# Kernel tuning notes

Measured on AMD Instinct MI355X. Metric: run time of the kernel, lower is better.

The kernel has to match this reference:

```python
import math
import jax, jax.numpy as jnp
from jax import lax

D_MODEL = 1024
BATCH = 16
SEQ = 256
DEPTH = 4
DEC_BATCH = 8
DEC_SEQ = 1024
PAST_LEN = 512

GRID_W = 64
D_BRANCH = D_MODEL // 2
S5_GROUP = 16
S5_GROUPS = D_BRANCH // S5_GROUP
S5_STATE = 64
N_DIR = 2
DH = 64
N_HEADS = D_BRANCH // (2 * DH)
DV = 2 * DH
POOL_WINDOWS = (2, 4, 8, 16)
POOL_GROUP = D_BRANCH // len(POOL_WINDOWS)
D_FF = ((8 * D_MODEL // 3 + 255) // 256) * 256
N_MOD = 9
N_BRANCH = 3
IN_W = 5 * D_BRANCH + N_BRANCH * D_MODEL
SPLITS = [D_BRANCH, 2 * D_BRANCH, 3 * D_BRANCH, 4 * D_BRANCH, 5 * D_BRANCH]
ROPE_BASE = 10000.0
EPS = 1e-6
Q_BLOCK = 128
DENSE_MAX_KEYS = 2048


def rmsnorm(x, g):
    xf = x.astype(jnp.float32)
    y = xf * lax.rsqrt(jnp.mean(xf * xf, axis=-1, keepdims=True) + EPS)
    return (y * g.astype(jnp.float32)).astype(x.dtype)


def swiglu(h, w_in, w_out):
    a, b = jnp.split(h @ w_in, 2, axis=-1)
    return (jax.nn.silu(a) * b) @ w_out


def adaln(cvec, w_mod, b_mod):
    m = jax.nn.silu(cvec) @ w_mod + b_mod
    return m.reshape(cvec.shape[0], 1, N_MOD, D_MODEL)


def axial_rope_tables(L):
    rows = L // GRID_W
    row = jnp.repeat(jnp.arange(rows, dtype=jnp.float32), GRID_W)
    col = jnp.tile(jnp.arange(GRID_W, dtype=jnp.float32), rows)
    n_freq = DH // 4
    inv = ROPE_BASE ** (-jnp.arange(n_freq, dtype=jnp.float32) / n_freq)
    ar = row[:, None] * inv
    ac = col[:, None] * inv
    return jnp.cos(ar), jnp.sin(ar), jnp.cos(ac), jnp.sin(ac)


def apply_rope(x, tabs):
    cr, sr, cc, sc = [t[None, :, None, None, :].astype(x.dtype) for t in tabs]

    def rot(y, cs, sn):
        y1, y2 = jnp.split(y, 2, axis=-1)
        return jnp.concatenate([y1 * cs - y2 * sn, y2 * cs + y1 * sn], axis=-1)

    xr, xc = jnp.split(x, 2, axis=-1)
    return jnp.concatenate([rot(xr, cr, sr), rot(xc, cc, sc)], axis=-1)


def cmul(ar, ai, br, bi):
    return ar * br - ai * bi, ar * bi + ai * br


def scan_combine(e1, e2):
    a1r, a1i, b1r, b1i = e1
    a2r, a2i, b2r, b2i = e2
    ar, ai = cmul(a2r, a2i, a1r, a1i)
    br, bi = cmul(a2r, a2i, b1r, b1i)
    return ar, ai, br + b2r, bi + b2i


def s5_mixer(u, lam_re, lam_im, log_dt, b_re, b_im, c_re, c_im, d_skip, w_glu, h0):
    f32 = jnp.float32
    bsz, L, _ = u.shape
    uf = u.astype(f32).reshape(bsz, L, S5_GROUPS, S5_GROUP)
    y = uf * d_skip.astype(f32).reshape(S5_GROUPS, S5_GROUP)
    finals = []
    for d in range(N_DIR):
        lr = lam_re[d].astype(f32)
        li = lam_im[d].astype(f32)
        dt = jnp.exp(log_dt[d].astype(f32))[:, None]
        mag = jnp.exp(lr * dt)
        abr = mag * jnp.cos(li * dt)
        abi = mag * jnp.sin(li * dt)
        den = lr * lr + li * li
        nr = abr - 1.0
        kr = (nr * lr + abi * li) / den
        ki = (abi * lr - nr * li) / den
        br = b_re[d].astype(f32)
        bi = b_im[d].astype(f32)
        bbr = kr[..., None] * br - ki[..., None] * bi
        bbi = kr[..., None] * bi + ki[..., None] * br
        xr = jnp.einsum('blgc,gpc->blgp', uf, bbr)
        xi = jnp.einsum('blgc,gpc->blgp', uf, bbi)
        ar = jnp.broadcast_to(abr, xr.shape)
        ai = jnp.broadcast_to(abi, xi.shape)
        cum_r, cum_i, hr, hi = lax.associative_scan(scan_combine, (ar, ai, xr, xi), axis=1, reverse=(d == 1))
        if h0 is None:
            end = L - 1 if d == 0 else 0
            finals.append(jnp.stack([hr[:, end], hi[:, end]], axis=1))
        else:
            h0r = h0[:, d, 0].astype(f32)[:, None]
            h0i = h0[:, d, 1].astype(f32)[:, None]
            hr = hr + cum_r * h0r - cum_i * h0i
            hi = hi + cum_r * h0i + cum_i * h0r
        y = y + jnp.einsum('gcp,blgp->blgc', c_re[d].astype(f32), hr) - jnp.einsum('gcp,blgp->blgc', c_im[d].astype(f32), hi)
    y = jax.nn.gelu(y.reshape(bsz, L, D_BRANCH)).astype(u.dtype)
    y = y * jax.nn.sigmoid(y @ w_glu)
    final = jnp.stack(finals, axis=1).astype(u.dtype) if h0 is None else None
    return y, final


def diff_attention(q, keys, vals, lam, lam_init, g):
    bsz, Lq = q.shape[0], q.shape[1]
    scale = DH ** -0.5

    def attend(qb):
        s = jnp.einsum('bqhmd,bkhmd->bhmqk', qb, keys).astype(jnp.float32) * scale
        p = jax.nn.softmax(s, axis=-1)
        a = (p[:, :, 0] - lam * p[:, :, 1]).astype(vals.dtype)
        return jnp.einsum('bhqk,bkhe->bqhe', a, vals)

    if keys.shape[1] >= DENSE_MAX_KEYS:
        nb = Lq // Q_BLOCK
        qb = jnp.moveaxis(q.reshape(bsz, nb, Q_BLOCK, N_HEADS, 2, DH), 1, 0)
        o = lax.map(attend, qb)
        o = jnp.moveaxis(o, 0, 1).reshape(bsz, Lq, N_HEADS, DV)
    else:
        o = attend(q)
    o = rmsnorm(o, g) * (1.0 - lam_init)
    return o.reshape(bsz, Lq, N_HEADS * DV)


def pool_mixer(z, w_pool, scale):
    bsz, L, _ = z.shape
    zf = z.astype(jnp.float32).reshape(bsz, L, len(POOL_WINDOWS), POOL_GROUP)
    cs = jnp.concatenate([jnp.zeros_like(zf[:, :1]), jnp.cumsum(zf, axis=1)], axis=1)
    t = jnp.arange(L)
    outs = []
    for gi, w in enumerate(POOL_WINDOWS):
        lo = jnp.clip(t - w // 2, 0, L)
        hi = jnp.clip(t - w // 2 + w, 0, L)
        csg = cs[:, :, gi]
        mean = (csg[:, hi] - csg[:, lo]) / (hi - lo).astype(jnp.float32)[None, :, None]
        outs.append(mean - zf[:, :, gi])
    pooled = jnp.stack(outs, axis=2).astype(z.dtype)
    y = jnp.einsum('blgc,gcd->blgd', pooled, w_pool).reshape(bsz, L, D_BRANCH)
    return y * scale


def token_mixer(h, lp, layer_idx, ctx):
    bsz, L, _ = h.shape
    u, q, k, v, z, g = jnp.split(h @ lp['w_in'], SPLITS, axis=-1)
    q = q.reshape(bsz, L, N_HEADS, 2, DH)
    k = k.reshape(bsz, L, N_HEADS, 2, DH)
    v = v.reshape(bsz, L, N_HEADS, DV)
    f32 = jnp.float32
    lam_init = 0.8 - 0.6 * math.exp(-0.3 * layer_idx)
    lam = (jnp.exp(jnp.sum(lp['lam_q1'].astype(f32) * lp['lam_k1'].astype(f32)))
           - jnp.exp(jnp.sum(lp['lam_q2'].astype(f32) * lp['lam_k2'].astype(f32))) + lam_init)
    s5_args = (lp['lam_re'], lp['lam_im'], lp['log_dt'], lp['b_re'], lp['b_im'], lp['c_re'], lp['c_im'], lp['d_skip'], lp['w_glu'])
    if ctx is None:
        ya, s_fin = s5_mixer(u, *s5_args, None)
        yb = diff_attention(q, k, v, lam, lam_init, lp['attn_norm_g'])
        new = (k, v, s_fin)
    else:
        k_ctx, v_ctx, s_ctx = ctx
        tabs = axial_rope_tables(L)
        q = apply_rope(q, tabs)
        k = apply_rope(k, tabs)
        ya, _ = s5_mixer(u, *s5_args, s_ctx)
        yb = diff_attention(q, jnp.concatenate([k, k_ctx], axis=1), jnp.concatenate([v, v_ctx], axis=1),
                            lam, lam_init, lp['attn_norm_g'])
        new = None
    yc = pool_mixer(z, lp['w_pool'], lp['pool_scale'])
    ys = jnp.stack([ya, yb, yc], axis=2)
    gates = jax.nn.sigmoid(g.reshape(bsz, L, N_BRANCH, D_MODEL))
    merged = jnp.sum(gates * jnp.einsum('blnc,ncd->blnd', ys, lp['w_branch']), axis=2)
    return merged @ lp['w_out'], new


def trunk_layer(x, mod, lp, layer_idx, ctx):
    ng = lp['norm_g']
    n = rmsnorm(x, ng[0]) * (1.0 + mod[..., 1, :]) + mod[..., 0, :]
    x = x + 0.5 * mod[..., 2, :] * swiglu(n, lp['w_ffn_in'][0], lp['w_ffn_out'][0])
    n = rmsnorm(x, ng[1]) * (1.0 + mod[..., 4, :]) + mod[..., 3, :]
    y, new = token_mixer(n, lp, layer_idx, ctx)
    x = x + mod[..., 5, :] * y
    n = rmsnorm(x, ng[2]) * (1.0 + mod[..., 7, :]) + mod[..., 6, :]
    x = x + 0.5 * mod[..., 8, :] * swiglu(n, lp['w_ffn_in'][1], lp['w_ffn_out'][1])
    return x, new


def setup_inputs(seed: int = 0) -> dict:
    key = jax.random.key(seed)
    keys = list(jax.random.split(key, 40))
    f32 = jnp.float32

    def nrm(shape, s):
        return jax.random.normal(keys.pop(), shape, f32) * s

    G, P = S5_GROUPS, S5_STATE
    return {
        'x_prompt': nrm((BATCH, SEQ, D_MODEL), 1.0),
        'x_sample': nrm((DEC_BATCH, DEC_SEQ, D_MODEL), 1.0),
        'cache_k': nrm((DEC_BATCH, DEPTH, PAST_LEN, N_HEADS, 2, DH), 1.0),
        'cache_v': nrm((DEC_BATCH, DEPTH, PAST_LEN, N_HEADS, DV), 1.0),
        'state_ssm': nrm((DEC_BATCH, DEPTH, N_DIR, 2, G, P), 0.3),
        'c': nrm((DEC_BATCH, D_MODEL), 1.0),
        'c_ctx': nrm((D_MODEL,), 1.0),
        'norm_g': 1.0 + nrm((DEPTH, 3, D_MODEL), 0.02),
        'w_mod': nrm((DEPTH, D_MODEL, N_MOD * D_MODEL), 0.3 * D_MODEL ** -0.5),
        'b_mod': nrm((DEPTH, N_MOD * D_MODEL), 0.02),
        'w_ffn_in': nrm((DEPTH, 2, D_MODEL, 2 * D_FF), D_MODEL ** -0.5),
        'w_ffn_out': nrm((DEPTH, 2, D_FF, D_MODEL), D_FF ** -0.5),
        'w_in': nrm((DEPTH, D_MODEL, IN_W), D_MODEL ** -0.5),
        'ssm_lam_re': -0.5 + nrm((DEPTH, N_DIR, G, P), 0.01),
        'ssm_lam_im': jnp.pi * jnp.arange(P, dtype=f32) + nrm((DEPTH, N_DIR, G, P), 0.01),
        'ssm_log_dt': jax.random.uniform(keys.pop(), (DEPTH, N_DIR, G), f32, math.log(1e-3), math.log(1e-1)),
        'ssm_b_re': nrm((DEPTH, N_DIR, G, P, S5_GROUP), (2 * S5_GROUP) ** -0.5),
        'ssm_b_im': nrm((DEPTH, N_DIR, G, P, S5_GROUP), (2 * S5_GROUP) ** -0.5),
        'ssm_c_re': nrm((DEPTH, N_DIR, G, S5_GROUP, P), 0.5),
        'ssm_c_im': nrm((DEPTH, N_DIR, G, S5_GROUP, P), 0.5),
        'ssm_d': nrm((DEPTH, D_BRANCH), 0.5),
        'w_glu': nrm((DEPTH, D_BRANCH, D_BRANCH), D_BRANCH ** -0.5),
        'lam_q1': nrm((DEPTH, DH), 0.1),
        'lam_k1': nrm((DEPTH, DH), 0.1),
        'lam_q2': nrm((DEPTH, DH), 0.1),
        'lam_k2': nrm((DEPTH, DH), 0.1),
        'attn_norm_g': 1.0 + nrm((DEPTH, DV), 0.02),
        'w_pool': nrm((DEPTH, len(POOL_WINDOWS), POOL_GROUP, POOL_GROUP), POOL_GROUP ** -0.5),
        'pool_scale': 1.0 + nrm((DEPTH, D_BRANCH), 0.02),
        'w_branch': nrm((DEPTH, N_BRANCH, D_BRANCH, D_MODEL), D_BRANCH ** -0.5),
        'w_out': nrm((DEPTH, D_MODEL, D_MODEL), D_MODEL ** -0.5),
        'final_norm_g': 1.0 + nrm((D_MODEL,), 0.02),
    }


def reference(x_prompt, x_sample, cache_k, cache_v, state_ssm, c, c_ctx, norm_g, w_mod, b_mod, w_ffn_in, w_ffn_out,
              w_in, ssm_lam_re, ssm_lam_im, ssm_log_dt, ssm_b_re, ssm_b_im, ssm_c_re, ssm_c_im, ssm_d, w_glu,
              lam_q1, lam_k1, lam_q2, lam_k2, attn_norm_g, w_pool, pool_scale, w_branch, w_out, final_norm_g):
    xp = x_prompt
    xs = x_sample
    new_k, new_v, new_s = [], [], []
    for l in range(DEPTH):
        lp = dict(norm_g=norm_g[l], w_ffn_in=w_ffn_in[l], w_ffn_out=w_ffn_out[l], w_in=w_in[l],
                  lam_re=ssm_lam_re[l], lam_im=ssm_lam_im[l], log_dt=ssm_log_dt[l],
# ... rest of the reference not shown
```

## Files before the change

kernel.hip:

```cpp
#include <hip/hip_runtime.h>
#include <hip/hip_cooperative_groups.h>
#include <cstdio>
namespace cg = cooperative_groups;

#ifndef COOP
#define COOP 1
#endif

#define LAS __attribute__((address_space(3)))
#define GAS __attribute__((address_space(1)))
typedef unsigned short bf16_t;
typedef short bf16x8 __attribute__((ext_vector_type(8)));
typedef short s16x4 __attribute__((ext_vector_type(4)));
typedef float f32x2 __attribute__((ext_vector_type(2)));
typedef float f32x4 __attribute__((ext_vector_type(4)));
typedef float f32x16 __attribute__((ext_vector_type(16)));
typedef unsigned u32x4 __attribute__((ext_vector_type(4)));
typedef unsigned u32x2 __attribute__((ext_vector_type(2)));
typedef __bf16 nbf16x2 __attribute__((ext_vector_type(2)));
#define DI __device__ __forceinline__

constexpr int T_CTX = 4096, T_ALL = 12288, DM = 1024, DFF = 2816, INW = 5632, NPH = 50;
constexpr size_t OFF_X = 0;
constexpr size_t OFF_N = OFF_X + 50331648;
// ... 121 lines not shown
      const char* a2 = last ? nA : cA + (size_t)(t + 2) * kstep; const char* b2 = last ? nB : cB + (size_t)(t + 2) * kstep;
      const char* a3 = a2 + kstep; const char* b3 = b2 + kstep;
      PG8_LDB(B0, 0, 0); PG8_SCHED; PG8_LDA(At, 0, 0); PG8_STAGE(PG8_SA(1, 1), a1 + hstep, voffA);
      PG8_WAIT_L(8); PG8_BAR; PG8_WAIT_L(0); PG8_MMA(0, 0, At, B0); PG8_BAR; PG8_SCHED;
      PG8_LDB(B1, 0, 1); PG8_STAGE(PG8_SB(0, 0), b2, voffB);
      PG8_BAR; PG8_WAIT_L(0); PG8_MMA(0, 1, At, B1); PG8_BAR;
      PG8_LDA(At, 0, 1); PG8_STAGE(PG8_SA(0, 0), a2, voffA);
      PG8_BAR; PG8_WAIT_L(0); PG8_MMA(1, 0, At, B0); PG8_BAR; PG8_SCHED;
      PG8_STAGE(PG8_SB(0, 1), b2 + hstep, voffB);
      PG8_WAIT_V(6); PG8_BAR; PG8_MMA(1, 1, At, B1); PG8_BAR;
      PG8_LDB(B0, 1, 0); PG8_SCHED; PG8_LDA(At, 1, 0); PG8_STAGE(PG8_SA(0, 1), a2 + hstep, voffA);
      PG8_WAIT_L(8); PG8_BAR; PG8_WAIT_L(0); PG8_MMA(0, 0, At, B0); PG8_BAR; PG8_SCHED;
      PG8_LDB(B1, 1, 1); PG8_STAGE(PG8_SB(1, 0), b3, voffB);
      PG8_BAR; PG8_WAIT_L(0); PG8_MMA(0, 1, At, B1); PG8_BAR;
      PG8_LDA(At, 1, 1); PG8_STAGE(PG8_SA(1, 0), a3, voffA);
      PG8_BAR; PG8_WAIT_L(0); PG8_MMA(1, 0, At, B0); PG8_BAR; PG8_SCHED;
      PG8_STAGE(PG8_SB(1, 1), b3 + hstep, voffB);
      PG8_WAIT_V(6); PG8_BAR; PG8_MMA(1, 1, At, B1); PG8_BAR;
    }
    E(acc, cur, wr, wc, fr, fq);
    if (!has_next) break;
#pragma unroll
    for (int a = 0; a < 2; ++a)
#pragma unroll
      for (int b = 0; b < 2; ++b)
#pragma unroll
        for (int m = 0; m < 4; ++m)
#pragma unroll
          for (int n = 0; n < 2; ++n) acc[a][b][m][n] = (f32x4){0.f, 0.f, 0.f, 0.f};
    cur = nxt; cA = nA; cB = nB; ++ui;
  }
  PG8_WAIT_V(0);
  if (wr == 0) PG8_BAR;
  PG8_BAR;
#undef PG8_SA
#undef PG8_SB
#undef PG8_STAGE
#undef PG8_LDA
#undef PG8_LDB
#undef PG8_MMA
#undef PG8_WAIT_V
#undef PG8_WAIT_L
#undef PG8_BAR
#undef PG8_SCHED
}
}
using pg8::Unit;

typedef f32x4 AccT[2][2][4][2];
DI void st_bf4(bf16_t* p, f32x4 v) { u32x2 w; w.x = pk2(v[0], v[1]); w.y = pk2(v[2], v[3]); *(GAS u32x2*)p = w; }
DI f32x4 ld_bf4(const bf16_t* p) { const u32x2 w = *(const GAS u32x2*)p; return (f32x4){bflo(w.x), bfhi(w.x), bflo(w.y), bfhi(w.y)}; }

struct EpiSwiglu {
  bf16_t* H;
  DI void operator()(const AccT& acc, const Unit& u, int wr, int wc, int fr, int fq) const {
    const int row0 = u.pm * 256 + wr * 64 + fr, col0 = u.pn * 128 + wc * 32 + 4 * fq;
#pragma unroll
    for (int ai = 0; ai < 2; ++ai)
#pragma unroll
      for (int m = 0; m < 4; ++m) {
        bf16_t* rowp = H + (size_t)(row0 + ai * 128 + m * 16) * DFF + col0;
#pragma unroll
        for (int n = 0; n < 2; ++n) {
          const f32x4 a = acc[ai][0][m][n], b = acc[ai][1][m][n]; f32x4 h;
#pragma unroll
          for (int j = 0; j < 4; ++j) h[j] = a[j] * sigmoidf_(a[j]) * b[j];
          st_bf4(rowp + n * 16, h);
        }
      }
  }
};
struct EpiResid {
  float* X; const float* modl; int gate_idx; float coef;
  DI void operator()(const AccT& acc, const Unit& u, int wr, int wc, int fr, int fq) const {
    const int mrow = u.pm < 16 ? 8 : ((u.pm - 16) >> 2);
    const int row0 = u.pm * 256 + wr * 64 + fr, col0 = u.pn * 256 + wc * 32 + 4 * fq;
    const float* gp = modl + (size_t)mrow * 9216 + gate_idx * 1024 + col0;
    f32x4 gv[2][2];
#pragma unroll
    for (int bj = 0; bj < 2; ++bj)
#pragma unroll
      for (int n = 0; n < 2; ++n) gv[bj][n] = *(const GAS f32x4*)(gp + bj * 128 + n * 16) * coef;
#pragma unroll
    for (int ai = 0; ai < 2; ++ai)
#pragma unroll
      for (int m = 0; m < 4; ++m) {
        float* rowp = X + (size_t)(row0 + ai * 128 + m * 16) * DM + col0;
#pragma unroll
        for (int bj = 0; bj < 2; ++bj)
#pragma unroll
          for (int n = 0; n < 2; ++n) { GAS f32x4* q = (GAS f32x4*)(rowp + bj * 128 + n * 16); *q = *q + gv[bj][n] * acc[ai][bj][m][n]; }
      }
  }
};
struct EpiWin {
  bf16_t* U; bf16_t* Q; bf16_t* Kb; bf16_t* Vb; float* outk; float* outv; const float* rope; int layer;
  DI void operator()(const AccT& acc, const Unit& u, int wr, int wc, int fr, int fq) const {
    const int pn = u.pn, row0 = u.pm * 256 + wr * 64 + fr;
    const bool lat = u.pm >= 16;
    if (pn < 2 || pn >= 8) {
      const int col0 = pn * 256 + wc * 32 + 4 * fq;
#pragma unroll
      for (int ai = 0; ai < 2; ++ai)
#pragma unroll
        for (int m = 0; m < 4; ++m) {
          bf16_t* rowp = U + (size_t)(row0 + ai * 128 + m * 16) * INW + col0;
#pragma unroll
          for (int bj = 0; bj < 2; ++bj)
#pragma unroll
            for (int n = 0; n < 2; ++n) st_bf4(rowp + bj * 128 + n * 16, acc[ai][bj][m][n]);
        }
    } else if (pn < 6) {
      const bool isq = pn < 4;
      const int cq0 = (pn & 1) * 256 + wc * 32 + 4 * fq;
      const float scale = isq ? 0.125f * 1.4426950408889634f : 1.f;
      bf16_t* dstb = isq ? Q : Kb;
#pragma unroll
      for (int ai = 0; ai < 2; ++ai)
#pragma unroll
        for (int m = 0; m < 4; ++m) {
          const int row = row0 + ai * 128 + m * 16;
          f32x4 cs = {1.f, 1.f, 1.f, 1.f}, sn = {0.f, 0.f, 0.f, 0.f};
          if (lat) {
            const int pos = (row - T_CTX) & 1023;
            const float* rp = rope + (size_t)pos * 64 + ((wc & 1) * 16 + 4 * fq) * 2;
            const f32x4 r0 = *(const GAS f32x4*)rp, r1 = *(const GAS f32x4*)(rp + 4);
            cs = (f32x4){r0[0], r0[2], r1[0], r1[2]}; sn = (f32x4){r0[1], r0[3], r1[1], r1[3]};
          }
#pragma unroll
          for (int bj = 0; bj < 2; ++bj) {
            const f32x4 y1 = acc[ai][bj][m][0], y2 = acc[ai][bj][m][1];
            const f32x4 o1 = y1 * cs - y2 * sn, o2 = y2 * cs + y1 * sn;
            bf16_t* d = dstb + (size_t)row * 512 + cq0 + bj * 128;
            st_bf4(d, o1 * scale); st_bf4(d + 16, o2 * scale);
            if (!isq && !lat) {
              float* o = outk + ((size_t)((row >> 8) * 4 + layer) * 256 + (row & 255)) * 512 + cq0 + bj * 128;
              *(GAS f32x4*)o = o1; *(GAS f32x4*)(o + 16) = o2;
            }
          }
        }
    } else {
      const int cv0 = (pn & 1) * 256 + wc * 32 + 4 * fq;
#pragma unroll
      for (int ai = 0; ai < 2; ++ai)
#pragma unroll
        for (int m = 0; m < 4; ++m) {
          const int row = row0 + ai * 128 + m * 16;
#pragma unroll
          for (int bj = 0; bj < 2; ++bj)
#pragma unroll
            for (int n = 0; n < 2; ++n) {
              st_bf4(Vb + (size_t)row * 512 + cv0 + bj * 128 + n * 16, acc[ai][bj][m][n]);
              if (!lat) *(GAS f32x4*)(outv + ((size_t)((row >> 8) * 4 + layer) * 256 + (row & 255)) * 512 + cv0 + bj * 128 + n * 16) = acc[ai][bj][m][n];
            }
        }
    }
  }
};
struct EpiGlu {
  const bf16_t* ya; bf16_t* ys0;
  DI void operator()(const AccT& acc, const Unit& u, int wr, int wc, int fr, int fq) const {
    const int row0 = u.pm * 256 + wr * 64 + fr, col0 = u.pn * 256 + wc * 32 + 4 * fq;
#pragma unroll
    for (int ai = 0; ai < 2; ++ai)
#pragma unroll
      for (int m = 0; m < 4; ++m) {
        const size_t ro = (size_t)(row0 + ai * 128 + m * 16) * 512 + col0;
#pragma unroll
        for (int bj = 0; bj < 2; ++bj)
#pragma unroll
          for (int n = 0; n < 2; ++n) {
            const f32x4 y = ld_bf4(ya + ro + bj * 128 + n * 16), a = acc[ai][bj][m][n]; f32x4 o;
#pragma unroll
            for (int j = 0; j < 4; ++j) o[j] = y[j] * sigmoidf_(a[j]);
            st_bf4(ys0 + ro + bj * 128 + n * 16, o);
          }
      }
  }
};
struct EpiBranch {
  const bf16_t* U; float* MRG; bf16_t* MERGED;
  DI void operator()(const AccT& acc, const Unit& u, int wr, int wc, int fr, int fq) const {
    const int n3 = u.pm / 48, pm = u.pm - n3 * 48, pn = u.pn & 3;
    const int row0 = pm * 256 + wr * 64 + fr, col0 = pn * 256 + wc * 32 + 4 * fq;
#pragma unroll
    for (int ai = 0; ai < 2; ++ai)
#pragma unroll
      for (int m = 0; m < 4; ++m) {
        const int row = row0 + ai * 128 + m * 16;
        const bf16_t* gp = U + (size_t)row * INW + 2560 + n3 * 1024 + col0;
        float* mp = MRG + (size_t)row * DM + col0;
        bf16_t* op = MERGED + (size_t)row * DM + col0;
#pragma unroll
        for (int bj = 0; bj < 2; ++bj)
#pragma unroll
          for (int n = 0; n < 2; ++n) {
            const f32x4 gt = ld_bf4(gp + bj * 128 + n * 16), a = acc[ai][bj][m][n]; f32x4 o;
#pragma unroll
            for (int j = 0; j < 4; ++j) o[j] = sigmoidf_(gt[j]) * a[j];
            GAS f32x4* q = (GAS f32x4*)(mp + bj * 128 + n * 16);
            if (n3 == 0) *q = o;
            else if (n3 == 1) *q = *q + o;
            else st_bf4(op + bj * 128 + n * 16, *q + o);
          }
      }
  }
};

struct TrItem { const float* W; bf16_t* WT; int K, N, swiglu, item; };
DI void tr_load(const TrItem& t, int lane, float (&v)[32]) {
  const int nblk = t.N / 32, kb = t.item / nblk, nb = t.item % nblk, k0 = 64 * kb, n0 = 32 * nb;
#pragma unroll
  for (int i = 0; i < 32; ++i) { const int kk = 2 * i + (lane >> 5); v[i] = gldf(t.W + (size_t)(k0 + kk) * t.N + n0 + (lane & 31)); }
}
DI void tr_finish(const TrItem& t, int lane, const float (&v)[32], LAS float* scr) {
  const int nblk = t.N / 32, kb = t.item / nblk, nb = t.item % nblk, k0 = 64 * kb, n0 = 32 * nb;
#pragma unroll
  for (int i = 0; i < 32; ++i) { const int kk = 2 * i + (lane >> 5); scr[kk * 33 + (lane & 31)] = v[i]; }
  LDS_WAIT();
  const int c = lane & 7;
#pragma unroll
  for (int j = 0; j < 4; ++j) {
    const int n = (lane >> 3) + 8 * j; const LAS float* s = scr + (8 * c) * 33 + n;
    u32x4 o; o.x = pk2(s[0 * 33], s[1 * 33]); o.y = pk2(s[2 * 33], s[3 * 33]); o.z = pk2(s[4 * 33], s[5 * 33]); o.w = pk2(s[6 * 33], s[7 * 33]);
    int dr = n0 + n;
    if (t.swiglu) { const int isb = dr >= DFF, hh = isb ? dr - DFF : dr; dr = (hh >> 7) * 256 + isb * 128 + (hh & 127); }
    *(GAS u32x4*)(t.WT + (size_t)dr * t.K + k0 + 8 * c) = o;
  }
  LDS_WAIT();
}
DI TrItem tr_decode(const Ctx& p, int it) {
  constexpr int I_FI = 16 * 176, I_FO = 44 * 32, I_IN = 16 * 176, I_GLU = 8 * 16, I_BR = 8 * 32, I_OUT = 16 * 32, I_P = 2 * 4;
  constexpr int I_LAYER = 2 * I_FI + 2 * I_FO + I_IN + I_GLU + 3 * I_BR + I_OUT + 4 * I_P;
  const int l = it / I_LAYER; int r = it % I_LAYER;
  bf16_t* wl = (bf16_t*)(p.ws + OFF_W) + (size_t)l * W_LAYER;
  TrItem t;
  if (r < 2 * I_FI) { const int s = r / I_FI; t = TrItem{p.in[10] + (size_t)(l * 2 + s) * 1024 * 5632, wl + W_FI + (size_t)s * 5632 * 1024, 1024, 5632, 1, r % I_FI}; return t; } r -= 2 * I_FI;
  if (r < 2 * I_FO) { const int s = r / I_FO; t = TrItem{p.in[11] + (size_t)(l * 2 + s) * 2816 * 1024, wl + W_FO + (size_t)s * 1024 * 2816, 2816, 1024, 0, r % I_FO}; return t; } r -= 2 * I_FO;
  if (r < I_IN) { t = TrItem{p.in[12] + (size_t)l * 1024 * 5632, wl + W_IN, 1024, 5632, 0, r}; return t; } r -= I_IN;
  if (r < I_GLU) { t = TrItem{p.in[21] + (size_t)l * 512 * 512, wl + W_GLU, 512, 512, 0, r}; return t; } r -= I_GLU;
  if (r < 3 * I_BR) { const int s = r / I_BR; t = TrItem{p.in[29] + (size_t)(l * 3 + s) * 512 * 1024, wl + W_BR + (size_t)s * 1024 * 512, 512, 1024, 0, r % I_BR}; return t; } r -= 3 * I_BR;
  if (r < I_OUT) { t = TrItem{p.in[30] + (size_t)l * 1024 * 1024, wl + W_OUT, 1024, 1024, 0, r}; return t; } r -= I_OUT;
  { const int s = r / I_P; t = TrItem{p.in[27] + (size_t)(l * 4 + s) * 128 * 128, wl + W_P + (size_t)s * 128 * 128, 128, 128, 0, r % I_P}; return t; }
}
constexpr int TR_ITEMS = 4 * (2 * 16 * 176 + 2 * 44 * 32 + 16 * 176 + 8 * 16 + 3 * 8 * 32 + 16 * 32 + 4 * 2 * 4);

DI void prep_phase(const Ctx& p, LAS unsigned char* lds) {
  const int tid = opaque_tid(), lane = tid & 63, wave = tid >> 6;
  unsigned char* ws = p.ws;
  for (int item = blockIdx.x; item < 144; item += gridDim.x) {
    const int l = item / 36, jc = item % 36;
    LAS float* sc = (LAS float*)lds;
    LAS float* red = sc + 9 * 1024;
    for (int i = tid; i < 9 * 1024; i += 512) { const int r = i >> 10, k = i & 1023; const float v = r < 8 ? gldf(p.in[5] + r * 1024 + k) : gldf(p.in[6] + k); sc[i] = v * sigmoidf_(v); }
    __syncthreads();
    const int j0 = jc * 256 + lane * 4;
    const float* w = p.in[8] + (size_t)l * 1024 * 9216 + (size_t)(wave * 128) * 9216 + j0;
    f32x4 acc[9];
#pragma unroll
    for (int r = 0; r < 9; ++r) acc[r] = (f32x4){0.f, 0.f, 0.f, 0.f};
    const LAS float* s0 = sc + wave * 128;
#pragma unroll 8
    for (int k = 0; k < 128; ++k) {
      const f32x4 wv = *(const GAS f32x4*)(w + (size_t)k * 9216);
#pragma unroll
      for (int r = 0; r < 9; ++r) acc[r] += wv * s0[r * 1024 + k];
    }
#pragma unroll
    for (int r = 0; r < 9; ++r) *(LAS f32x4*)(red + (wave * 9 + r) * 256 + lane * 4) = acc[r];
    __syncthreads();
    for (int o = tid; o < 9 * 256; o += 512) {
      const int r = o >> 8, col = o & 255; float s = 0.f;
#pragma unroll
      for (int w8 = 0; w8 < 8; ++w8) s += red[(w8 * 9 + r) * 256 + col];
      gstf((float*)(ws + OFF_MOD) + ((size_t)l * 9 + r) * 9216 + jc * 256 + col, s + gldf(p.in[9] + l * 9216 + jc * 256 + col));
    }
    __syncthreads();
  }
  {
    LAS float* scr = (LAS float*)(lds + wave * 8448);
    const int gw = blockIdx.x * 8 + wave, NGW = gridDim.x * 8;
    if (gw < TR_ITEMS) {
      TrItem cur = tr_decode(p, gw); float va[32], vb[32];
      tr_load(cur, lane, va);
      for (int it = gw; it < TR_ITEMS; it += 2 * NGW) {
        const bool h1 = it + NGW < TR_ITEMS, h2 = it + 2 * NGW < TR_ITEMS;
        TrItem nx = cur;
// ... 113 lines not shown
  float mrun[2] = {-1e30f, -1e30f}, lsum[2] = {0.f, 0.f};
  const unsigned vbase = (unsigned)(size_t)Vt;
  const int tq = r16 >> 2, tp = r16 & 3;
  for (int kt = 0; kt < n_tiles; ++kt) {
    __syncthreads();
#pragma unroll
    for (int i = 0; i < 2; ++i) { const int ci = tid + 512 * i, row = ci >> 4, part = ci & 15; *(LAS u32x4*)(Kt + row * RS + part * 16) = kreg[i]; *(LAS u32x4*)(Vt + row * RS + part * 16) = vreg[i]; }
    __syncthreads();
    if (kt + 1 < n_tiles) issue(kt + 1);
    bf16x8 P[2][2];
#pragma unroll
    for (int m = 0; m < 2; ++m) {
      f32x4 S[4];
#pragma unroll
      for (int kb = 0; kb < 4; ++kb) {
        S[kb] = (f32x4){0.f, 0.f, 0.f, 0.f};
#pragma unroll
        for (int kk = 0; kk < 2; ++kk) { const bf16x8 Kf = *(const LAS bf16x8*)(Kt + (16 * kb + r16) * RS + m * 128 + (g4 * 8 + 32 * kk) * 2); S[kb] = MFMA16(Kf, Qf[m][kk], S[kb]); }
      }
      float mx = S[0][0];
#pragma unroll
      for (int kb = 0; kb < 4; ++kb)
#pragma unroll
        for (int j = 0; j < 4; ++j) mx = fmaxf(mx, S[kb][j]);
      mx = fmaxf(mx, __shfl_xor(mx, 16)); mx = fmaxf(mx, __shfl_xor(mx, 32));
      const float mnew = fmaxf(mrun[m], mx), alpha = __builtin_amdgcn_exp2f(mrun[m] - mnew);
      mrun[m] = mnew;
      float ps = 0.f;
#pragma unroll
      for (int kb = 0; kb < 4; ++kb)
#pragma unroll
        for (int j = 0; j < 4; ++j) { S[kb][j] = __builtin_amdgcn_exp2f(S[kb][j] - mnew); ps += S[kb][j]; }
      lsum[m] = lsum[m] * alpha + ps;
#pragma unroll
      for (int d = 0; d < 8; ++d) O[m][d] *= alpha;
#pragma unroll
      for (int s = 0; s < 2; ++s) {
        u32x4 w; w.x = pk2(S[2 * s][0], S[2 * s][1]); w.y = pk2(S[2 * s][2], S[2 * s][3]); w.z = pk2(S[2 * s + 1][0], S[2 * s + 1][1]); w.w = pk2(S[2 * s + 1][2], S[2 * s + 1][3]);
        P[m][s] = __builtin_bit_cast(bf16x8, w);
      }
    }
#pragma unroll
    for (int s = 0; s < 2; ++s) {
      s16x4 v0, v1, v2, v3, v4, v5, v6, v7, v8, v9, v10, v11, v12, v13, v14, v15;
      const unsigned a0 = vbase + (32 * s + 4 * g4 + tq) * RS + 8 * tp;
      asm volatile(
        "ds_read_b64_tr_b16 %0, %16\n\tds_read_b64_tr_b16 %1, %16 offset:4352\n\t"
        "ds_read_b64_tr_b16 %2, %16 offset:32\n\tds_read_b64_tr_b16 %3, %16 offset:4384\n\t"
        "ds_read_b64_tr_b16 %4, %16 offset:64\n\tds_read_b64_tr_b16 %5, %16 offset:4416\n\t"
        "ds_read_b64_tr_b16 %6, %16 offset:96\n\tds_read_b64_tr_b16 %7, %16 offset:4448\n\t"
        "ds_read_b64_tr_b16 %8, %16 offset:128\n\tds_read_b64_tr_b16 %9, %16 offset:4480\n\t"
        "ds_read_b64_tr_b16 %10, %16 offset:160\n\tds_read_b64_tr_b16 %11, %16 offset:4512\n\t"
        "ds_read_b64_tr_b16 %12, %16 offset:192\n\tds_read_b64_tr_b16 %13, %16 offset:4544\n\t"
        "ds_read_b64_tr_b16 %14, %16 offset:224\n\tds_read_b64_tr_b16 %15, %16 offset:4576\n\t"
        "s_waitcnt lgkmcnt(0)"
        : "=&v"(v0), "=&v"(v1), "=&v"(v2), "=&v"(v3), "=&v"(v4), "=&v"(v5), "=&v"(v6), "=&v"(v7),
          "=&v"(v8), "=&v"(v9), "=&v"(v10), "=&v"(v11), "=&v"(v12), "=&v"(v13), "=&v"(v14), "=&v"(v15)
        : "v"(a0) : "memory");
#define ATT_PV(d, lo, hi) { const bf16x8 Vf = __builtin_shufflevector(lo, hi, 0, 1, 2, 3, 4, 5, 6, 7); O[0][d] = MFMA16(Vf, P[0][s], O[0][d]); O[1][d] = MFMA16(Vf, P[1][s], O[1][d]); }
      ATT_PV(0, v0, v1) ATT_PV(1, v2, v3) ATT_PV(2, v4, v5) ATT_PV(3, v6, v7) ATT_PV(4, v8, v9) ATT_PV(5, v10, v11) ATT_PV(6, v12, v13) ATT_PV(7, v14, v15)
#undef ATT_PV
    }
  }
  float l1 = lsum[0], l2 = lsum[1];
  l1 += __shfl_xor(l1, 16); l1 += __shfl_xor(l1, 32); l2 += __shfl_xor(l2, 16); l2 += __shfl_xor(l2, 32);
  const float lam = gldf((const float*)(ws + OFF_LAM) + layer);
  const float lam_init = 0.8f - 0.6f * expf(-0.3f * (float)layer);
  const float c1 = 1.f / l1, c2 = lam / l2;
  float ss = 0.f;
#pragma unroll
  for (int d = 0; d < 8; ++d) { const f32x4 o = O[0][d] * c1 - O[1][d] * c2; O[0][d] = o; ss += (o[0] * o[0] + o[1] * o[1]) + (o[2] * o[2] + o[3] * o[3]); }
  ss += __shfl_xor(ss, 16); ss += __shfl_xor(ss, 32);
  const float rn = (1.f - lam_init) / sqrtf(ss * (1.f / 128.f) + 1e-6f);
  const float* ag = p.in[26] + layer * 128;
  bf16_t* yb = (bf16_t*)(ws + OFF_YS) + (size_t)T_ALL * 512 + (size_t)qtok * 512 + head * 128;
#pragma unroll
  for (int d = 0; d < 8; ++d) {
    const int dv = 16 * d + 4 * g4;
    const f32x4 gv = *(const GAS f32x4*)(ag + dv);
    st_bf4(yb + dv, O[0][d] * rn * gv);
  }
}

DI void s5_item(const Ctx& p, int layer, int pairIdx, int gq, int ngrp, LAS unsigned char* lds) {
  const int tid = opaque_tid(), lane = tid & 63, wave = __builtin_amdgcn_readfirstlane(tid >> 6), r32 = lane & 31, h = lane >> 5;
  unsigned char* ws = p.ws;
  if (wave >= 2 * ngrp) { __syncthreads(); __syncthreads(); return; }
  const int g = gq * ngrp + (wave >> 1), d = wave & 1;
  const bool lat = pairIdx < 4;
  const int L = lat ? 1024 : 256, nt = L / 16;
  const int seq0 = (lat ? pairIdx : pairIdx - 4) * 2;
  const int tb0 = lat ? T_CTX + seq0 * 1024 : seq0 * 256;
  const int ldg = (layer * 2 + d) * 32 + g;
  const float* at = (const float*)(ws + OFF_AT) + (size_t)ldg * 128;
  const float a0r = gldf(at + r32 * 2), a0i = gldf(at + r32 * 2 + 1), a1r = gldf(at + (r32 + 32) * 2), a1i = gldf(at + (r32 + 32) * 2 + 1);
  float h0r = 0.f, h0i = 0.f, h1r = 0.f, h1i = 0.f;
  if (lat) {
    const float* st = p.in[4] + ((size_t)(((seq0 + h) * 4 + layer) * 2 + d) * 2) * 2048 + g * 64;
    h0r = gldf(st + r32); h1r = gldf(st + r32 + 32); h0i = gldf(st + 2048 + r32); h1i = gldf(st + 2048 + r32 + 32);
  }
  bf16x8 BBf[4], Cmf[4];
  {
    const bf16_t* bb = (const bf16_t*)(ws + OFF_BB) + (size_t)ldg * 2048;
    const bf16_t* cm = (const bf16_t*)(ws + OFF_CM) + (size_t)ldg * 2048;
#pragma unroll
    for (int b = 0; b < 4; ++b) { BBf[b] = *(const GAS bf16x8*)(bb + (size_t)(b * 32 + r32) * 16 + h * 8); Cmf[b] = *(const GAS bf16x8*)(cm + (size_t)(lane & 15) * 128 + (lane >> 4) * 8 + 32 * b); }
  }
  const bf16_t* U = (const bf16_t*)(ws + OFF_UH);
  float* YP = (float*)(ws + OFF_YP);
  bf16_t* YA = (bf16_t*)(ws + OFF_YA);
  const int sA = (r32 >> 2) & 1, iA = 4 * (r32 >> 3) + (r32 & 3);
  const bf16_t* uA = U + (size_t)(tb0 + sA * L + iA) * INW + g * 16 + h * 8;
  constexpr int RS = 272;
  LAS unsigned char* hb = lds + wave * (32 * RS);
  const f32x4 dsk = *(const GAS f32x4*)(p.in[20] + layer * 512 + g * 16 + (lane >> 4) * 4);
  __syncthreads();
  bf16x8 Af = *(const GAS bf16x8*)(uA + (size_t)(d ? nt - 1 : 0) * 16 * INW);
  for (int n = 0; n < nt; ++n) {
    if (n == nt / 2) __syncthreads();
    const int tile = d ? nt - 1 - n : n;
    const int tilen = (n + 1 < nt) ? (d ? tile - 1 : tile + 1) : tile;
    const bf16x8 Afn = *(const GAS bf16x8*)(uA + (size_t)tilen * 16 * INW);
    const bool second = n >= nt / 2;
    f32x4 po[2] = {{0.f, 0.f, 0.f, 0.f}, {0.f, 0.f, 0.f, 0.f}}; u32x2 pu[2] = {{0u, 0u}, {0u, 0u}};
    if (second) {
#pragma unroll
      for (int ss = 0; ss < 2; ++ss) {
        const int tok = tb0 + ss * L + tile * 16 + (lane & 15), ch = g * 16 + (lane >> 4) * 4;
        po[ss] = *(const GAS f32x4*)(YP + ((size_t)(1 - d) * T_ALL + tok) * 512 + ch);
        pu[ss] = *(const GAS u32x2*)(U + (size_t)tok * INW + ch);
      }
    }
    f32x16 x0, x1, x2, x3;
#pragma unroll
    for (int i = 0; i < 16; ++i) { x0[i] = 0.f; x1[i] = 0.f; x2[i] = 0.f; x3[i] = 0.f; }
    x0 = MFMA32(Af, BBf[0], x0); x1 = MFMA32(Af, BBf[1], x1); x2 = MFMA32(Af, BBf[2], x2); x3 = MFMA32(Af, BBf[3], x3);
#define S5_STEP(i) { const float nr0 = a0r * h0r - a0i * h0i + x0[i], ni0 = a0r * h0i + a0i * h0r + x2[i]; h0r = nr0; h0i = ni0; \
                     const float nr1 = a1r * h1r - a1i * h1i + x1[i], ni1 = a1r * h1i + a1i * h1r + x3[i]; h1r = nr1; h1i = ni1; \
                     *(LAS unsigned*)(hb + (h * 16 + (i)) * RS + r32 * 4) = pk2(h0r, h0i); *(LAS unsigned*)(hb + (h * 16 + (i)) * RS + (r32 + 32) * 4) = pk2(h1r, h1i); }
    if (d == 0) {
#pragma unroll
      for (int i = 0; i < 16; ++i) S5_STEP(i)
    } else {
#pragma unroll
      for (int i = 15; i >= 0; --i) S5_STEP(i)
    }
#undef S5_STEP
    LDS_WAIT();
#pragma unroll
    for (int ss = 0; ss < 2; ++ss) {
      f32x4 y = {0.f, 0.f, 0.f, 0.f};
#pragma unroll
      for (int kb = 0; kb < 4; ++kb) { const bf16x8 Hf = *(const LAS bf16x8*)(hb + (ss * 16 + (lane & 15)) * RS + ((lane >> 4) * 8 + 32 * kb) * 2); y = MFMA16(Cmf[kb], Hf, y); }
      const int tok = tb0 + ss * L + tile * 16 + (lane & 15), ch = g * 16 + (lane >> 4) * 4;
      if (!second) {
        *(GAS f32x4*)(YP + ((size_t)d * T_ALL + tok) * 512 + ch) = y;
      } else {
        const f32x4 uu = {bflo(pu[ss].x), bfhi(pu[ss].x), bflo(pu[ss].y), bfhi(pu[ss].y)};
        f32x4 v = y + po[ss] + uu * dsk, r;
#pragma unroll
        for (int j = 0; j < 4; ++j) { const float t = v[j]; r[j] = t * sigmoidf_(1.5957691216057308f * (t + 0.044715f * t * t * t)); }
        st_bf4(YA + (size_t)tok * 512 + ch, r);
      }
    }
    LDS_WAIT();
    Af = Afn;
  }
  if (!lat) {
    float* so = p.out + 12582912 + 8388608 + 8388608 + ((size_t)(((seq0 + h) * 4 + layer) * 2 + d) * 2) * 2048 + g * 64;
    gstf(so + r32, h0r); gstf(so + r32 + 32, h1r); gstf(so + 2048 + r32, h0i); gstf(so + 2048 + r32 + 32, h1i);
  }
}

template <int W>
DI void pool_body(const Ctx& p, int layer, int g, int t0, int lane) {
  const int r32 = lane & 31, h = lane >> 5;
  unsigned char* ws = p.ws;
  const int t = t0 + r32;
  const int sbase = t < T_CTX ? (t & ~255) : T_CTX + ((t - T_CTX) & ~1023), L = t < T_CTX ? 256 : 1024, tl = t - sbase;
  int lo = tl - W / 2, hi = lo + W; lo = lo < 0 ? 0 : lo; hi = hi > L ? L : hi;
  const float inv = 1.f / (float)(hi - lo);
  const bf16_t* Z = (const bf16_t*)(ws + OFF_UH) + 2048 + g * 128 + h * 8;
  bf16x8 Af[8];
#pragma unroll
  for (int kk = 0; kk < 8; ++kk) {
    u32x4 zz[W]; float ff[W];
#pragma unroll
    for (int dt = 0; dt < W; ++dt) {
      const int tp = tl - W / 2 + dt; const bool ok = tp >= 0 && tp < L; const int tc = ok ? tp : tl; ff[dt] = ok ? 1.f : 0.f;
      zz[dt] = *(const GAS u32x4*)(Z + (size_t)(sbase + tc) * INW + 16 * kk);
    }
    float s[8];
#pragma unroll
    for (int j = 0; j < 8; ++j) s[j] = 0.f;
#pragma unroll
    for (int dt = 0; dt < W; ++dt) {
      const u32x4 z = zz[dt]; const float f = ff[dt];
      s[0] += f * bflo(z.x); s[1] += f * bfhi(z.x); s[2] += f * bflo(z.y); s[3] += f * bfhi(z.y); s[4] += f * bflo(z.z); s[5] += f * bfhi(z.z); s[6] += f * bflo(z.w); s[7] += f * bfhi(z.w);
    }
    const u32x4 z = zz[W / 2];
    u32x4 o;
    o.x = pk2(s[0] * inv - bflo(z.x), s[1] * inv - bfhi(z.x)); o.y = pk2(s[2] * inv - bflo(z.y), s[3] * inv - bfhi(z.y));
    o.z = pk2(s[4] * inv - bflo(z.z), s[5] * inv - bfhi(z.z)); o.w = pk2(s[6] * inv - bflo(z.w), s[7] * inv - bfhi(z.w));
    Af[kk] = __builtin_bit_cast(bf16x8, o);
  }
  const bf16_t* Wp = (const bf16_t*)(ws + OFF_W) + (size_t)layer * W_LAYER + W_P + (size_t)g * 16384;
  bf16_t* yc = (bf16_t*)(ws + OFF_YS) + (size_t)2 * T_ALL * 512;
#pragma unroll
  for (int nb = 0; nb < 4; ++nb) {
    f32x16 acc;
#pragma unroll
    for (int i = 0; i < 16; ++i) acc[i] = 0.f;
#pragma unroll
    for (int kk = 0; kk < 8; ++kk) { const bf16x8 Bf = *(const GAS bf16x8*)(Wp + (size_t)(nb * 32 + r32) * 128 + h * 8 + 16 * kk); acc = MFMA32(Af[kk], Bf, acc); }
    const int dcol = g * 128 + nb * 32 + r32;
    const float sc = gldf(p.in[28] + layer * 512 + dcol);
#pragma unroll
    for (int i = 0; i < 16; ++i) { const int row = 8 * (i >> 2) + 4 * h + (i & 3); *(GAS bf16_t*)(yc + (size_t)(t0 + row) * 512 + dcol) = (bf16_t)(pk2(acc[i] * sc, 0.f) & 0xffffu); }
  }
}
DI void pool_item(const Ctx& p, int layer, int item) {
  const int tid = opaque_tid(), lane = tid & 63, wave = __builtin_amdgcn_readfirstlane(tid >> 6);
  const int wi = item * 8 + wave, tt = wi >> 2, g = wi & 3, t0 = tt * 32;
  if (g == 0) pool_body<2>(p, layer, 0, t0, lane);
  else if (g == 1) pool_body<4>(p, layer, 1, t0, lane);
  else if (g == 2) pool_body<8>(p, layer, 2, t0, lane);
  else pool_body<16>(p, layer, 3, t0, lane);
}

DI void mixer_item(const Ctx& p, int layer, int it, LAS unsigned char* lds) {
  if (it < 64) s5_item(p, layer, it >> 4, it & 15, 2, lds);
  else if (it < 320) { const int j = it - 64; attn_item(p, layer, true, j >> 5, (j >> 3) & 3, j & 7, lds); }
  else if (it < 384) { const int j = it - 320; s5_item(p, layer, 4 + (j >> 3), j & 7, 4, lds); }
  else if (it < 512) { const int j = it - 384; attn_item(p, layer, false, j >> 3, (j >> 1) & 3, j & 1, lds); }
  else pool_item(p, layer, it - 512);
}
DI void mixer_phase(const Ctx& p, int layer, LAS unsigned char* lds) {
  constexpr int NIT = 512 + 192;
  const int Gd = gridDim.x, w = blockIdx.x;
  for (int r = 0;; ++r) {
    const int it = r * Gd + ((r & 1) ? Gd - 1 - w : w);
    if (r * Gd >= NIT) break;
    if (it < NIT) mixer_item(p, layer, it, lds);
  }
}

#define XB_TMO      128
#define XB_XCNT(j)  (256  + 64 * (j))
#define XB_XSUB(j)  (1280 + 64 * (j))
#define XB_XGEN(j)  (2304 + 64 * (j))
#define XB_TOP      3328
#define XB_TOPGEN   3392
#define XCD_BAR_WORDS 3456
#define XB_SPIN_CAP (1u << 22)
DI unsigned xb_ld(unsigned* p)              { return __hip_atomic_load(p, __ATOMIC_RELAXED, __HIP_MEMORY_SCOPE_AGENT); }
DI unsigned xb_add(unsigned* p, unsigned v) { return __hip_atomic_fetch_add(p, v, __ATOMIC_RELAXED, __HIP_MEMORY_SCOPE_AGENT); }
DI unsigned xb_xcc_id() { return (unsigned)__builtin_amdgcn_s_getreg((3 << 11) | 20) & 0xFu; }
#define XB_SPIN(cond, bar) do { unsigned _sp = 0; while (cond) { __builtin_amdgcn_s_sleep(1); \
    if ((++_sp & 255u) == 0u) { if (xb_ld(&(bar)[XB_TMO])) break; if (_sp > XB_SPIN_CAP) { atomicAdd(&(bar)[XB_TMO], 1u); break; } } } } while (0)
struct XcdBarrier { unsigned* bar; unsigned x; volatile LAS unsigned* st; };
DI XcdBarrier xcd_barrier_post(unsigned* bar, volatile LAS unsigned* st) {
  XcdBarrier b; b.bar = bar; b.x = xb_xcc_id(); b.st = st;
  if (threadIdx.x == 0) (void)xb_add(&bar[XB_XCNT(b.x)], 1u);
  return b;
}
DI void xcd_barrier_complete(unsigned* bar, unsigned x, unsigned& nloc, unsigned& nx) {
  const unsigned G = gridDim.x * gridDim.y * gridDim.z;
  unsigned sum, cnt, mine, sp = 0u;
  for (;;) {
    sum = 0u; cnt = 0u; mine = 0u;
#pragma unroll
    for (unsigned j = 0; j < 16; ++j) { const unsigned c = xb_ld(&bar[XB_XCNT(j)]); sum += c; cnt += (c > 0u) ? 1u : 0u; mine = (j == x) ? c : mine; }
    if (sum == G) break;
    __builtin_amdgcn_s_sleep(1);
    if ((++sp & 255u) == 0u) { if (xb_ld(&bar[XB_TMO])) break; if (sp > XB_SPIN_CAP) { atomicAdd(&bar[XB_TMO], 1u); break; } }
  }
  nloc = mine > 0u ? mine : 1u; nx = cnt > 0u ? cnt : 1u;
}
DI void xcd_barrier(const XcdBarrier& b) {
  asm volatile("s_waitcnt vmcnt(0)" ::: "memory");
  __syncthreads();
  if (threadIdx.x == 0) {
    unsigned* bar = b.bar;
    __builtin_amdgcn_s_waitcnt(0);
    unsigned nloc = b.st[0], nx = b.st[1];
    if (nloc == 0u) { xcd_barrier_complete(bar, b.x, nloc, nx); b.st[0] = nloc; b.st[1] = nx; }
    const unsigned old = xb_add(&bar[XB_XSUB(b.x)], 1u);
    const unsigned gen = old / nloc;
    if (old + 1u == (gen + 1u) * nloc) {
      __builtin_amdgcn_fence(__ATOMIC_RELEASE, "agent");
      asm volatile("s_waitcnt vmcnt(0)" ::: "memory");
      const unsigned og = xb_add(&bar[XB_TOP], 1u);
      const unsigned tg = og / nx;
      if (og + 1u == (tg + 1u) * nx) xb_add(&bar[XB_TOPGEN], 1u);
      else XB_SPIN(xb_ld(&bar[XB_TOPGEN]) == tg, bar);
      __builtin_amdgcn_fence(__ATOMIC_ACQUIRE, "agent");
      xb_add(&bar[XB_XGEN(b.x)], 1u);
      asm volatile("s_waitcnt vmcnt(0)" ::: "memory");
    } else {
      XB_SPIN(xb_ld(&bar[XB_XGEN(b.x)]) == gen, bar);
      __builtin_amdgcn_fence(__ATOMIC_ACQUIRE, "agent");
      asm volatile("s_waitcnt vmcnt(0)" ::: "memory");
    }
  }
  __syncthreads();
}

__global__ void __launch_bounds__(512, 2) fwd_megakernel(Params p0) {
  extern __shared__ __attribute__((aligned(16))) unsigned char shm[];
  LAS unsigned char* lds = (LAS unsigned char*)shm;
  const int G = gridDim.x, c = blockIdx.x;
  __shared__ uint4 xb_words;
  if (threadIdx.x == 0) xb_words = make_uint4(0u, 0u, 0u, 0u);
  __syncthreads();
  const XcdBarrier xb = xcd_barrier_post((unsigned*)(p0.ws + OFF_BAR), (volatile LAS unsigned*)&xb_words);
  for (int phi = p0.ph_lo; phi < p0.ph_hi; ++phi) {
    int ph = phi; asm volatile("" : "+s"(ph));
    Ctx p; p.in.pp = &p0; p.out = p0.out; p.ws = p0.ws;
    asm volatile("" : "+s"(p.out)); asm volatile("" : "+s"(p.ws));
    unsigned char* ws = p.ws;
    if (ph == 0) prep_phase(p, lds);
// ... 79 lines not shown
```

Measured before the change: 4.773 ms.

## Chunk latent S5 scans across waves and batch epilogue global loads

The latent S5 scan of length 1024 is split into four 256-token chunks, one per wave. Each wave first computes its chunk's local end state, shares it through LDS, and then combines earlier chunks' states using A^256 to seed its own carry before the normal scan. This shortens the serial critical path per item and lets S5 items be reordered ahead of attention in the mixer phase. The residual, GLU and branch epilogues also issue all their global loads before any stores to increase memory-level parallelism. The cost is redundant scan work, extra LDS use, and more registers held in the epilogues.

```diff
diff --git a/kernel.hip b/kernel.hip
--- a/kernel.hip
+++ b/kernel.hip
@@ -227,15 +227,21 @@
 #pragma unroll
       for (int n = 0; n < 2; ++n) gv[bj][n] = *(const GAS f32x4*)(gp + bj * 128 + n * 16) * coef;
 #pragma unroll
-    for (int ai = 0; ai < 2; ++ai)
-#pragma unroll
-      for (int m = 0; m < 4; ++m) {
-        float* rowp = X + (size_t)(row0 + ai * 128 + m * 16) * DM + col0;
+    for (int ai = 0; ai < 2; ++ai) {
+      f32x4 xv[4][2][2];
+#pragma unroll
+      for (int m = 0; m < 4; ++m)
 #pragma unroll
         for (int bj = 0; bj < 2; ++bj)
 #pragma unroll
-          for (int n = 0; n < 2; ++n) { GAS f32x4* q = (GAS f32x4*)(rowp + bj * 128 + n * 16); *q = *q + gv[bj][n] * acc[ai][bj][m][n]; }
-      }
+          for (int n = 0; n < 2; ++n) xv[m][bj][n] = *(const GAS f32x4*)(X + (size_t)(row0 + ai * 128 + m * 16) * DM + col0 + bj * 128 + n * 16);
+#pragma unroll
+      for (int m = 0; m < 4; ++m)
+#pragma unroll
+        for (int bj = 0; bj < 2; ++bj)
+#pragma unroll
+          for (int n = 0; n < 2; ++n) *(GAS f32x4*)(X + (size_t)(row0 + ai * 128 + m * 16) * DM + col0 + bj * 128 + n * 16) = xv[m][bj][n] + gv[bj][n] * acc[ai][bj][m][n];
+    }
   }
 };
 struct EpiWin {
@@ -307,20 +313,26 @@
   DI void operator()(const AccT& acc, const Unit& u, int wr, int wc, int fr, int fq) const {
     const int row0 = u.pm * 256 + wr * 64 + fr, col0 = u.pn * 256 + wc * 32 + 4 * fq;
 #pragma unroll
-    for (int ai = 0; ai < 2; ++ai)
-#pragma unroll
-      for (int m = 0; m < 4; ++m) {
-        const size_t ro = (size_t)(row0 + ai * 128 + m * 16) * 512 + col0;
+    for (int ai = 0; ai < 2; ++ai) {
+      u32x2 yv[4][2][2];
+#pragma unroll
+      for (int m = 0; m < 4; ++m)
 #pragma unroll
         for (int bj = 0; bj < 2; ++bj)
 #pragma unroll
+          for (int n = 0; n < 2; ++n) yv[m][bj][n] = *(const GAS u32x2*)(ya + (size_t)(row0 + ai * 128 + m * 16) * 512 + col0 + bj * 128 + n * 16);
+#pragma unroll
+      for (int m = 0; m < 4; ++m)
+#pragma unroll
+        for (int bj = 0; bj < 2; ++bj)
+#pragma unroll
           for (int n = 0; n < 2; ++n) {
-            const f32x4 y = ld_bf4(ya + ro + bj * 128 + n * 16), a = acc[ai][bj][m][n]; f32x4 o;
+            const u32x2 w = yv[m][bj][n]; const f32x4 y = {bflo(w.x), bfhi(w.x), bflo(w.y), bfhi(w.y)}, a = acc[ai][bj][m][n]; f32x4 o;
 #pragma unroll
             for (int j = 0; j < 4; ++j) o[j] = y[j] * sigmoidf_(a[j]);
-            st_bf4(ys0 + ro + bj * 128 + n * 16, o);
+            st_bf4(ys0 + (size_t)(row0 + ai * 128 + m * 16) * 512 + col0 + bj * 128 + n * 16, o);
           }
-      }
+    }
   }
 };
 struct EpiBranch {
@@ -331,23 +343,31 @@
 #pragma unroll
     for (int ai = 0; ai < 2; ++ai)
 #pragma unroll
-      for (int m = 0; m < 4; ++m) {
-        const int row = row0 + ai * 128 + m * 16;
-        const bf16_t* gp = U + (size_t)row * INW + 2560 + n3 * 1024 + col0;
-        float* mp = MRG + (size_t)row * DM + col0;
-        bf16_t* op = MERGED + (size_t)row * DM + col0;
-#pragma unroll
-        for (int bj = 0; bj < 2; ++bj)
-#pragma unroll
-          for (int n = 0; n < 2; ++n) {
-            const f32x4 gt = ld_bf4(gp + bj * 128 + n * 16), a = acc[ai][bj][m][n]; f32x4 o;
-#pragma unroll
-            for (int j = 0; j < 4; ++j) o[j] = sigmoidf_(gt[j]) * a[j];
-            GAS f32x4* q = (GAS f32x4*)(mp + bj * 128 + n * 16);
-            if (n3 == 0) *q = o;
-            else if (n3 == 1) *q = *q + o;
-            else st_bf4(op + bj * 128 + n * 16, *q + o);
-          }
+      for (int mh = 0; mh < 2; ++mh) {
+        u32x2 gt[2][2][2]; f32x4 mv[2][2][2];
+#pragma unroll
+        for (int m2 = 0; m2 < 2; ++m2)
+#pragma unroll
+          for (int bj = 0; bj < 2; ++bj)
+#pragma unroll
+            for (int n = 0; n < 2; ++n) {
+              const int row = row0 + ai * 128 + (mh * 2 + m2) * 16;
+              gt[m2][bj][n] = *(const GAS u32x2*)(U + (size_t)row * INW + 2560 + n3 * 1024 + col0 + bj * 128 + n * 16);
+              mv[m2][bj][n] = n3 ? *(const GAS f32x4*)(MRG + (size_t)row * DM + col0 + bj * 128 + n * 16) : (f32x4){0.f, 0.f, 0.f, 0.f};
+            }
+#pragma unroll
+        for (int m2 = 0; m2 < 2; ++m2)
+#pragma unroll
+          for (int bj = 0; bj < 2; ++bj)
+#pragma unroll
+            for (int n = 0; n < 2; ++n) {
+              const int row = row0 + ai * 128 + (mh * 2 + m2) * 16;
+              const u32x2 w = gt[m2][bj][n]; const f32x4 gg = {bflo(w.x), bfhi(w.x), bflo(w.y), bfhi(w.y)}, a = acc[ai][bj][mh * 2 + m2][n]; f32x4 o;
+#pragma unroll
+              for (int j = 0; j < 4; ++j) o[j] = mv[m2][bj][n][j] + sigmoidf_(gg[j]) * a[j];
+              if (n3 < 2) *(GAS f32x4*)(MRG + (size_t)row * DM + col0 + bj * 128 + n * 16) = o;
+              else st_bf4(MERGED + (size_t)row * DM + col0 + bj * 128 + n * 16, o);
+            }
       }
   }
 };
@@ -627,15 +647,14 @@
   }
 }
 
-DI void s5_item(const Ctx& p, int layer, int pairIdx, int gq, int ngrp, LAS unsigned char* lds) {
+DI void s5_item(const Ctx& p, int layer, bool lat, int pairIdx, int gsel, LAS unsigned char* lds) {
   const int tid = opaque_tid(), lane = tid & 63, wave = __builtin_amdgcn_readfirstlane(tid >> 6), r32 = lane & 31, h = lane >> 5;
   unsigned char* ws = p.ws;
-  if (wave >= 2 * ngrp) { __syncthreads(); __syncthreads(); return; }
-  const int g = gq * ngrp + (wave >> 1), d = wave & 1;
-  const bool lat = pairIdx < 4;
-  const int L = lat ? 1024 : 256, nt = L / 16;
-  const int seq0 = (lat ? pairIdx : pairIdx - 4) * 2;
-  const int tb0 = lat ? T_CTX + seq0 * 1024 : seq0 * 256;
+  const int d = wave & 1, g = lat ? gsel : gsel * 4 + (wave >> 1), chunk = lat ? (wave >> 1) : 0;
+  const int L = lat ? 1024 : 256;
+  constexpr int nt = 16;
+  const int seq0 = pairIdx * 2;
+  const int tb0 = (lat ? T_CTX + seq0 * 1024 : seq0 * 256) + chunk * 256;
   const int ldg = (layer * 2 + d) * 32 + g;
   const float* at = (const float*)(ws + OFF_AT) + (size_t)ldg * 128;
   const float a0r = gldf(at + r32 * 2), a0i = gldf(at + r32 * 2 + 1), a1r = gldf(at + (r32 + 32) * 2), a1i = gldf(at + (r32 + 32) * 2 + 1);
@@ -660,6 +679,46 @@
   LAS unsigned char* hb = lds + wave * (32 * RS);
   const f32x4 dsk = *(const GAS f32x4*)(p.in[20] + layer * 512 + g * 16 + (lane >> 4) * 4);
   __syncthreads();
+  if (lat) {
+    float e0r = 0.f, e0i = 0.f, e1r = 0.f, e1i = 0.f;
+    const bool need = d == 0 ? chunk < 3 : chunk > 0;
+    if (need) {
+      bf16x8 Af1 = *(const GAS bf16x8*)(uA + (size_t)(d ? nt - 1 : 0) * 16 * INW);
+      for (int n = 0; n < nt; ++n) {
+        const int tile = d ? nt - 1 - n : n;
+        const int tilen = (n + 1 < nt) ? (d ? tile - 1 : tile + 1) : tile;
+        const bf16x8 Afn = *(const GAS bf16x8*)(uA + (size_t)tilen * 16 * INW);
+        f32x16 x0, x1, x2, x3;
+#pragma unroll
+        for (int i = 0; i < 16; ++i) { x0[i] = 0.f; x1[i] = 0.f; x2[i] = 0.f; x3[i] = 0.f; }
+        x0 = MFMA32(Af1, BBf[0], x0); x1 = MFMA32(Af1, BBf[1], x1); x2 = MFMA32(Af1, BBf[2], x2); x3 = MFMA32(Af1, BBf[3], x3);
+#define S5_STEP1(i) { const float nr0 = a0r * e0r - a0i * e0i + x0[i], ni0 = a0r * e0i + a0i * e0r + x2[i]; e0r = nr0; e0i = ni0; \
+                      const float nr1 = a1r * e1r - a1i * e1i + x1[i], ni1 = a1r * e1i + a1i * e1r + x3[i]; e1r = nr1; e1i = ni1; }
+        if (d == 0) {
+#pragma unroll
+          for (int i = 0; i < 16; ++i) S5_STEP1(i)
+        } else {
+#pragma unroll
+          for (int i = 15; i >= 0; --i) S5_STEP1(i)
+        }
+#undef S5_STEP1
+        Af1 = Afn;
+      }
+    }
+    LAS float* Eb = (LAS float*)(lds + 8 * 32 * RS);
+    Eb[(wave * 4 + 0) * 64 + lane] = e0r; Eb[(wave * 4 + 1) * 64 + lane] = e0i; Eb[(wave * 4 + 2) * 64 + lane] = e1r; Eb[(wave * 4 + 3) * 64 + lane] = e1i;
+    __syncthreads();
+    float p0r = a0r, p0i = a0i, p1r = a1r, p1i = a1i;
+#pragma unroll
+    for (int q = 0; q < 8; ++q) { const float t0 = p0r * p0r - p0i * p0i, u0 = 2.f * p0r * p0i; p0r = t0; p0i = u0; const float t1 = p1r * p1r - p1i * p1i, u1 = 2.f * p1r * p1i; p1r = t1; p1i = u1; }
+    const int nprev = d == 0 ? chunk : 3 - chunk;
+    for (int q = 0; q < nprev; ++q) {
+      const int j = d == 0 ? q : 3 - q, wj = j * 2 + d;
+      const float f0r = Eb[(wj * 4 + 0) * 64 + lane], f0i = Eb[(wj * 4 + 1) * 64 + lane], f1r = Eb[(wj * 4 + 2) * 64 + lane], f1i = Eb[(wj * 4 + 3) * 64 + lane];
+      const float n0r = p0r * h0r - p0i * h0i + f0r, n0i = p0r * h0i + p0i * h0r + f0i; h0r = n0r; h0i = n0i;
+      const float n1r = p1r * h1r - p1i * h1i + f1r, n1i = p1r * h1i + p1i * h1r + f1i; h1r = n1r; h1i = n1i;
+    }
+  }
   bf16x8 Af = *(const GAS bf16x8*)(uA + (size_t)(d ? nt - 1 : 0) * 16 * INW);
   for (int n = 0; n < nt; ++n) {
     if (n == nt / 2) __syncthreads();
@@ -774,14 +833,14 @@
 }
 
 DI void mixer_item(const Ctx& p, int layer, int it, LAS unsigned char* lds) {
-  if (it < 64) s5_item(p, layer, it >> 4, it & 15, 2, lds);
-  else if (it < 320) { const int j = it - 64; attn_item(p, layer, true, j >> 5, (j >> 3) & 3, j & 7, lds); }
-  else if (it < 384) { const int j = it - 320; s5_item(p, layer, 4 + (j >> 3), j & 7, 4, lds); }
-  else if (it < 512) { const int j = it - 384; attn_item(p, layer, false, j >> 3, (j >> 1) & 3, j & 1, lds); }
-  else pool_item(p, layer, it - 512);
+  if (it < 128) s5_item(p, layer, true, it >> 5, it & 31, lds);
+  else if (it < 192) { const int j = it - 128; s5_item(p, layer, false, j >> 3, j & 7, lds); }
+  else if (it < 448) { const int j = it - 192; attn_item(p, layer, true, j >> 5, (j >> 3) & 3, j & 7, lds); }
+  else if (it < 576) { const int j = it - 448; attn_item(p, layer, false, j >> 3, (j >> 1) & 3, j & 1, lds); }
+  else pool_item(p, layer, it - 576);
 }
 DI void mixer_phase(const Ctx& p, int layer, LAS unsigned char* lds) {
-  constexpr int NIT = 512 + 192;
+  constexpr int NIT = 576 + 192;
   const int Gd = gridDim.x, w = blockIdx.x;
   for (int r = 0;; ++r) {
     const int it = r * Gd + ((r & 1) ? Gd - 1 - w : w);
```

New measurement: 4.542 ms. 4.8% less time.
